# Kernel optimization log

Hardware: AMD Instinct MI355X
Metric: run time of the kernel (lower is better)

## Reference

```python
"""Two-layer hybrid bidirectional encoder trunk (interleaved token mixers, DeepNorm post-LN, adaLN conditioning).

Layer i uses token mixer (i mod 2): 0 -> 2-D neighbourhood attention over the 64-wide token grid,
1 -> grouped Fourier token mixing (real part of the 2-D DFT per channel group) + linear map.
Every layer is followed by a gated ConvFFN (depthwise width-3 centred conv before the activation).
Each sub-layer: u = x*(1+scale)+shift ; x <- LayerNorm(alpha*x + (1+gate)*f(u)), with shift/scale/gate
produced from the per-sequence conditioning vector c.

Inputs:  x (BATCH, SEQ, D_MODEL) float32, c (BATCH, D_MODEL) float32, plus parameters.
Output:  (BATCH, SEQ, D_MODEL).
"""
import jax, jax.numpy as jnp
from jax import lax
import numpy as np

D_MODEL = 1024
BATCH = 8
SEQ = 4096
DEPTH = 2

N_MIXERS = 2
GRID_W = 64
NA_HEADS = 16
NA_HEAD_DIM = D_MODEL // NA_HEADS
NA_WIN_ROWS = 8
NA_WIN_COLS = 16
FN_GROUPS = 8
FN_GROUP_DIM = D_MODEL // FN_GROUPS
D_FF = ((8 * D_MODEL // 3 + 127) // 128) * 128
CONV_W = 3
LN_EPS = 1e-5
ALPHA = (2.0 * DEPTH) ** 0.25
BETA = (8.0 * DEPTH) ** -0.25
N_NA_LAYERS = (DEPTH + 1) // 2
N_FN_LAYERS = DEPTH // 2


def layer_norm(x, g, b):
    xf = x.astype(jnp.float32)
    mu = jnp.mean(xf, axis=-1, keepdims=True)
    var = jnp.mean(jnp.square(xf - mu), axis=-1, keepdims=True)
    y = (xf - mu) * lax.rsqrt(var + LN_EPS)
    return (y * g.astype(jnp.float32) + b.astype(jnp.float32)).astype(x.dtype)


def neighborhood_attention(u, w_qkv, rpb, w_o):
    B, S, D = u.shape
    rows = S // GRID_W
    kr = min(NA_WIN_ROWS, rows)
    qkv = jnp.einsum('bsd,de->bse', u, w_qkv)
    q, k, v = jnp.split(qkv, 3, axis=-1)
    grid = lambda t: t.reshape(B, rows, GRID_W, NA_HEADS, NA_HEAD_DIM)
    q = grid(q) * (NA_HEAD_DIM ** -0.5)
    k = grid(k)
    v = grid(v)
    qcol = np.arange(GRID_W)
    col_start = np.clip(qcol - NA_WIN_COLS // 2, 0, GRID_W - NA_WIN_COLS)
    kcol = np.arange(GRID_W)
    col_in = (kcol[None, :] >= col_start[:, None]) & (kcol[None, :] < col_start[:, None] + NA_WIN_COLS)
    dc_idx = np.clip(kcol[None, :] - qcol[:, None] + NA_WIN_COLS - 1, 0, 2 * NA_WIN_COLS - 2)
    row_start = np.clip(np.arange(rows) - kr // 2, 0, rows - kr)
    col_mask = jnp.asarray(col_in)[None, None, :, None, :]

    def one_row(args):
        r, rs = args
        q_r = lax.dynamic_index_in_dim(q, r, axis=1, keepdims=False)
        k_b = lax.dynamic_slice_in_dim(k, rs, kr, axis=1)
        v_b = lax.dynamic_slice_in_dim(v, rs, kr, axis=1)
        s = jnp.einsum('bqhd,bikhd->bhqik', q_r, k_b, preferred_element_type=jnp.float32)
        dr_idx = rs + jnp.arange(kr) - r + NA_WIN_ROWS - 1
        bias = rpb[:, dr_idx[None, :, None], dc_idx[:, None, :]]
        s = s + bias[None].astype(jnp.float32)
        s = jnp.where(col_mask, s, -jnp.inf)
        p = jax.nn.softmax(s.reshape(B, NA_HEADS, GRID_W, kr * GRID_W), axis=-1)
        p = p.reshape(B, NA_HEADS, GRID_W, kr, GRID_W).astype(v_b.dtype)
        return jnp.einsum('bhqik,bikhd->bqhd', p, v_b)

    out = lax.map(one_row, (jnp.arange(rows, dtype=jnp.int32), jnp.asarray(row_start, dtype=jnp.int32)))
    out = jnp.transpose(out, (1, 0, 2, 3, 4)).reshape(B, S, D)
    return jnp.einsum('bsd,de->bse', out, w_o)


def fourier_mix(u, w_o):
    B, S, D = u.shape
    ug = u.astype(jnp.float32).reshape(B, S, FN_GROUPS, FN_GROUP_DIM)
    y = jnp.fft.fftn(ug, axes=(1, 3), norm='ortho').real
    y = y.reshape(B, S, D).astype(u.dtype)
    return jnp.einsum('bsd,de->bse', y, w_o)


def conv_ffn(u, w_up, conv_w, conv_b, w_down):
    S = u.shape[1]
    a, g = jnp.split(jnp.einsum('bsd,df->bsf', u, w_up), 2, axis=-1)
    half = CONV_W // 2
    ap = jnp.pad(a, ((0, 0), (half, half), (0, 0)))
    a = conv_b + sum(ap[:, j:j + S] * conv_w[j] for j in range(CONV_W))
    h = jax.nn.gelu(a) * g
    return jnp.einsum('bsf,fd->bsd', h, w_down)


def setup_inputs(seed: int = 0) -> dict:
    key = jax.random.key(seed)
    ks = jax.random.split(key, 20)
    D, F = D_MODEL, D_FF
    nrm = lambda k, shape, s: jax.random.normal(k, shape, jnp.float32) * s
    x = nrm(ks[0], (BATCH, SEQ, D), 1.0)
    c = nrm(ks[1], (BATCH, D), 1.0)
    ada_w = nrm(ks[2], (DEPTH, D, 6 * D), 0.1 * D ** -0.5)
    ada_b = nrm(ks[3], (DEPTH, 6 * D), 0.01)
    w_qk = nrm(ks[4], (N_NA_LAYERS, D, 2 * D), D ** -0.5)
    w_v = nrm(ks[5], (N_NA_LAYERS, D, D), BETA * D ** -0.5)
    na_w_qkv = jnp.concatenate([w_qk, w_v], axis=-1)
    na_rpb = nrm(ks[6], (N_NA_LAYERS, NA_HEADS, 2 * NA_WIN_ROWS - 1, 2 * NA_WIN_COLS - 1), 0.02)
    na_w_o = nrm(ks[7], (N_NA_LAYERS, D, D), BETA * D ** -0.5)
    fn_w_o = nrm(ks[8], (N_FN_LAYERS, D, D), BETA * D ** -0.5)
    ln1_g = 1.0 + nrm(ks[9], (DEPTH, D), 0.01)
    ln1_b = nrm(ks[10], (DEPTH, D), 0.01)
    ffn_w_up = nrm(ks[11], (DEPTH, D, 2 * F), BETA * D ** -0.5)
    ffn_conv_w = nrm(ks[12], (DEPTH, CONV_W, F), CONV_W ** -0.5)
    ffn_conv_b = nrm(ks[13], (DEPTH, F), 0.01)
    ffn_w_down = nrm(ks[14], (DEPTH, F, D), BETA * F ** -0.5)
    ln2_g = 1.0 + nrm(ks[15], (DEPTH, D), 0.01)
    ln2_b = nrm(ks[16], (DEPTH, D), 0.01)
    return {"x": x, "c": c, "ada_w": ada_w, "ada_b": ada_b,
            "na_w_qkv": na_w_qkv, "na_rpb": na_rpb, "na_w_o": na_w_o, "fn_w_o": fn_w_o,
            "ln1_g": ln1_g, "ln1_b": ln1_b,
            "ffn_w_up": ffn_w_up, "ffn_conv_w": ffn_conv_w, "ffn_conv_b": ffn_conv_b, "ffn_w_down": ffn_w_down,
            "ln2_g": ln2_g, "ln2_b": ln2_b}


def reference(x, c, ada_w, ada_b, na_w_qkv, na_rpb, na_w_o, fn_w_o, ln1_g, ln1_b,
              ffn_w_up, ffn_conv_w, ffn_conv_b, ffn_w_down, ln2_g, ln2_b):
    cs = jax.nn.silu(c)
    for i in range(DEPTH):
        mod = jnp.einsum('bd,de->be', cs, ada_w[i]) + ada_b[i]
        sh1, sc1, g1, sh2, sc2, g2 = jnp.split(mod[:, None, :], 6, axis=-1)
        u = x * (1.0 + sc1) + sh1
        j = i // N_MIXERS
        if i % N_MIXERS == 0:
            y = neighborhood_attention(u, na_w_qkv[j], na_rpb[j], na_w_o[j])
        else:
            y = fourier_mix(u, fn_w_o[j])
        x = layer_norm(ALPHA * x + (1.0 + g1) * y, ln1_g[i], ln1_b[i])
        u = x * (1.0 + sc2) + sh2
        y = conv_ffn(u, ffn_w_up[i], ffn_conv_w[i], ffn_conv_b[i], ffn_w_down[i])
        x = layer_norm(ALPHA * x + (1.0 + g2) * y, ln2_g[i], ln2_b[i])
    return x
```

## Files before the change

### kernel.hip

```cpp
#include <hip/hip_runtime.h>
#include <hip/hip_cooperative_groups.h>
#include <cstdio>
#include <cstdint>
namespace cg = cooperative_groups;

#ifndef MK_ONE_LAUNCH
#define MK_ONE_LAUNCH 1
#endif

namespace pg8 {
#define PG8_LAS __attribute__((address_space(3)))
typedef _Float16 h16;
typedef _Float16 h16x8 __attribute__((ext_vector_type(8)));
typedef _Float16 h16x2 __attribute__((ext_vector_type(2)));
typedef float f32x4 __attribute__((ext_vector_type(4)));
typedef float f32x2 __attribute__((ext_vector_type(2)));
typedef unsigned u32x4 __attribute__((ext_vector_type(4)));
typedef unsigned u32x2 __attribute__((ext_vector_type(2)));
constexpr int BM = 256, BK = 64, HALF = 128, HTB = HALF * BK * 2  , STAGE_BYTES = 8 * HTB, NXCD = 8, WGM = 8;

__host__ __device__ __forceinline__ int lds_byte(int r, int c) { const int st = (r >> 4) * 2 + (c >> 5), rr = r & 15, cc = c & 31, ob = rr * 64 + cc * 2; return st * 1024 + (ob ^ (((ob >> 9) & 1) << 5)); }
__host__ __device__ __forceinline__ void stage_rc(int b, int& R, int& C) { const int st = b / 1024, sb = b % 1024, swz = sb ^ (((sb >> 9) & 1) << 5); R = (st >> 1) * 16 + swz / 64; C = (st & 1) * 32 + (swz % 64) / 2; }
__host__ __device__ __forceinline__ int perm32(int rho) { const int n = rho >> 4, i = rho & 15; return 8 * (i >> 2) + 4 * n + (i & 3); }

// ... 2 lines not shown

struct StaticOrder {
    int nM, nN, nwg, G, c;
    __host__ __device__ void init(int M, int N, int G_, int c_) { nM = M / BM; nN = N / BM; nwg = nM * nN; G = G_; c = c_; }
    __host__ __device__ bool next(int i, Unit& u) const {
        const long L = (long)i * G + c; if (L >= nwg) return false;
        int wgid = (int)L; { const int q = nwg / NXCD, r = nwg % NXCD, xcd = wgid % NXCD, off = wgid / NXCD; wgid = (xcd < r ? xcd * (q + 1) : r * (q + 1) + (xcd - r) * q) + off; }
        const int nig = WGM * nN, gid = wgid / nig, fm = gid * WGM, gsz = (nM - fm) < WGM ? (nM - fm) : WGM;
        u.pm = fm + ((wgid % nig) % gsz); u.pn = (wgid % nig) / gsz; return true;
    }
    __device__ __forceinline__ void a_ready(const Unit&) const {}
    __device__ __forceinline__ void done(const Unit&) const {}
};

__device__ __forceinline__ unsigned pk_h2(float lo, float hi) { h16x2 v; v.x = (h16)lo; v.y = (h16)hi; return __builtin_bit_cast(unsigned, v); }


struct EpiH16 {
    static constexpr bool PERM = true, AFTER_DRAIN = false;
    h16* O; int ldc; int split_cols; size_t split_stride; int scale_cols; float scale;
    __device__ __forceinline__ void operator()(const f32x4 (&acc)[2][2][4][2], const Unit& u, int wr, int wc, int fr, int fq) const {
        const int row0 = u.pm * BM + wr * 64 + fr; int colt = u.pn * BM; h16* base = O;
        const float sc = (colt < scale_cols) ? scale : 1.f;
        if (split_cols) { const int t = colt / split_cols; base += (size_t)t * split_stride; colt -= t * split_cols; }
        const int col0 = colt + wc * 32 + 8 * fq;
#pragma unroll
        for (int ai = 0; ai < 2; ++ai)
#pragma unroll
            for (int m = 0; m < 4; ++m) { h16* rowp = base + (size_t)(row0 + ai * HALF + m * 16) * ldc + col0;
#pragma unroll
                for (int bj = 0; bj < 2; ++bj) { const f32x4 v0 = acc[ai][bj][m][0] * sc, v1 = acc[ai][bj][m][1] * sc;
                    u32x4 w; w.x = pk_h2(v0[0], v0[1]); w.y = pk_h2(v0[2], v0[3]); w.z = pk_h2(v1[0], v1[1]); w.w = pk_h2(v1[2], v1[3]);
                    *(u32x4*)(rowp + bj * HALF) = w; } }
    }
};

struct EpiF1 {
    static constexpr bool PERM = true, AFTER_DRAIN = false;
    h16* PQT;
    __device__ __forceinline__ void operator()(const f32x4 (&acc)[2][2][4][2], const Unit& u, int wr, int wc, int fr, int fq) const {
        const int b = u.pn >> 4, s0 = (u.pn & 15) * 256 + wc * 32 + 8 * fq;
#pragma unroll
        for (int ai = 0; ai < 2; ++ai)
#pragma unroll
            for (int m = 0; m < 4; ++m) { h16* rowp = PQT + (size_t)(b * 1024 + u.pm * 128 + wr * 64 + m * 16 + fr) * 8192 + ai * 4096 + s0;
#pragma unroll
                for (int bj = 0; bj < 2; ++bj) { const f32x4 v0 = acc[ai][bj][m][0], v1 = acc[ai][bj][m][1];
                    u32x4 w; w.x = pk_h2(v0[0], v0[1]); w.y = pk_h2(v0[2], v0[3]); w.z = pk_h2(v1[0], v1[1]); w.w = pk_h2(v1[2], v1[3]);
                    *(u32x4*)(rowp + bj * HALF) = w; } }
    }
};

struct EpiRes {
    static constexpr bool PERM = false, AFTER_DRAIN = false;
    const float* res; const float* stats; const float* gam; const float* bet; const float* gate; float* out;
    __device__ __forceinline__ void operator()(const f32x4 (&acc)[2][2][4][2], const Unit& u, int wr, int wc, int fr, int fq) const {
        const int b = u.pm >> 4; const float ALPHA = 1.41421356237f;
#pragma unroll
        for (int bj = 0; bj < 2; ++bj)
#pragma unroll
            for (int n = 0; n < 2; ++n) {
                const int col = u.pn * BM + bj * HALF + wc * 32 + n * 16 + 4 * fq;
                const f32x4 gt = *(const f32x4*)(gate + b * 6144 + col) + 1.0f;
                f32x4 gm = (f32x4){1.f, 1.f, 1.f, 1.f}, bt = (f32x4){0.f, 0.f, 0.f, 0.f};
                if (stats) { gm = *(const f32x4*)(gam + col); bt = *(const f32x4*)(bet + col); }
#pragma unroll
                for (int ai = 0; ai < 2; ++ai)
#pragma unroll
                    for (int m = 0; m < 4; ++m) {
                        const int row = u.pm * BM + ai * HALF + wr * 64 + m * 16 + fr;
                        f32x4 r = *(const f32x4*)(res + (size_t)row * 1024 + col);
                        if (stats) { const f32x2 st = *(const f32x2*)(stats + 2 * row); r = (r - st.x) * st.y * gm + bt; }
                        const f32x4 o = r * ALPHA + gt * acc[ai][bj][m][n];
                        *(f32x4*)(out + (size_t)row * 1024 + col) = o;
                    }
            }
    }
};

__device__ __forceinline__ float dpp_prev(float old, float src) {
    return __builtin_bit_cast(float, __builtin_amdgcn_update_dpp(__builtin_bit_cast(int, old), __builtin_bit_cast(int, src), 0x111, 0xf, 0xf, false)); }
__device__ __forceinline__ float dpp_next(float old, float src) {
    return __builtin_bit_cast(float, __builtin_amdgcn_update_dpp(__builtin_bit_cast(int, old), __builtin_bit_cast(int, src), 0x101, 0xf, 0xf, false)); }
__device__ __forceinline__ float dpp_ror1(float src) {
    return __builtin_bit_cast(float, __builtin_amdgcn_update_dpp(0, __builtin_bit_cast(int, src), 0x121, 0xf, 0xf, false)); }
__device__ __forceinline__ float dpp_ror15(float src) {
    return __builtin_bit_cast(float, __builtin_amdgcn_update_dpp(0, __builtin_bit_cast(int, src), 0x12f, 0xf, 0xf, false)); }
__device__ __forceinline__ float gelu_tanh(float v) {
    const float y = v + 0.044715f * v * v * v;
    const float e = __builtin_amdgcn_exp2f(-2.302208198f * y);
    return v * __builtin_amdgcn_rcpf(1.0f + e);
}

struct EpiUp {
    static constexpr bool PERM = true, AFTER_DRAIN = false;
    const float* cw; const float* cb; h16* H; float* edge;
    __device__ __forceinline__ void operator()(const f32x4 (&acc)[2][2][4][2], const Unit& u, int wr, int wc, int fr, int fq) const {
        const int f0 = u.pn * 128 + wc * 32 + 8 * fq;
        f32x4 w0[2], w1[2], w2[2], bb[2];
#pragma unroll
        for (int n = 0; n < 2; ++n) { w0[n] = *(const f32x4*)(cw + f0 + 4 * n); w1[n] = *(const f32x4*)(cw + 2816 + f0 + 4 * n); w2[n] = *(const f32x4*)(cw + 2 * 2816 + f0 + 4 * n); bb[n] = *(const f32x4*)(cb + f0 + 4 * n); }
#pragma unroll
        for (int ai = 0; ai < 2; ++ai) {
            const int blk = u.pm * 4 + ai * 2 + wr;
            float* eb = edge + (size_t)blk * 6 * 2816 + f0;
#pragma unroll
            for (int m = 0; m < 4; ++m) {
                unsigned pk[4];
#pragma unroll
                for (int n = 0; n < 2; ++n) {
                    const f32x4 a = acc[ai][0][m][n], g = acc[ai][1][m][n];
                    f32x4 hv;
#pragma unroll
                    for (int j = 0; j < 4; ++j) {
                        const float po = (m > 0) ? dpp_ror1(acc[ai][0][m > 0 ? m - 1 : 0][n][j]) : 0.f;
                        const float no = (m < 3) ? dpp_ror15(acc[ai][0][m < 3 ? m + 1 : 3][n][j]) : 0.f;
                        const float p = dpp_prev(po, a[j]), q = dpp_next(no, a[j]);
                        const float v = bb[n][j] + w0[n][j] * p + w1[n][j] * a[j] + w2[n][j] * q;
                        hv[j] = gelu_tanh(v) * g[j];
                    }
                    pk[2 * n] = pk_h2(hv[0], hv[1]); pk[2 * n + 1] = pk_h2(hv[2], hv[3]);
                    if (m == 0) { if (fr == 0) { *(f32x4*)(eb + 0 * 2816 + 4 * n) = a; *(f32x4*)(eb + 4 * 2816 + 4 * n) = g; } if (fr == 1) *(f32x4*)(eb + 1 * 2816 + 4 * n) = a; }
                    if (m == 3) { if (fr == 14) *(f32x4*)(eb + 2 * 2816 + 4 * n) = a; if (fr == 15) { *(f32x4*)(eb + 3 * 2816 + 4 * n) = a; *(f32x4*)(eb + 5 * 2816 + 4 * n) = g; } }
                }
                const int row = u.pm * BM + ai * HALF + wr * 64 + m * 16 + fr;
                u32x4 w; w.x = pk[0]; w.y = pk[1]; w.z = pk[2]; w.w = pk[3];
                *(u32x4*)(H + (size_t)row * 2816 + f0) = w;
            }
        }
// ... 87 lines not shown
            PG8_BAR; PG8_WAIT_L(0); PG8_MMA(1, 0, At, B0); PG8_BAR; PG8_SCHED;
            PG8_STAGE(PG8_SB(1, 1), b3 + hstepB, voffB);
            PG8_WAIT_V(6); PG8_BAR; PG8_MMA(1, 1, At, B1); PG8_BAR;
            }
        }
        if constexpr (ALIGN_EPI) { if (wr == 0) PG8_BAR; }
        if constexpr (!Epi::AFTER_DRAIN) { E(acc, cur, wr, wc, fr, fq); S.done(cur); }
        if (!has_next) break;
#pragma unroll
        for (int a = 0; a < 2; ++a)
#pragma unroll
            for (int b = 0; b < 2; ++b)
#pragma unroll
                for (int m = 0; m < 4; ++m)
#pragma unroll
                    for (int n = 0; n < 2; ++n) acc[a][b][m][n] = (f32x4){0.f, 0.f, 0.f, 0.f};
        cur = nxt; cA = nA; cB = nB; ++ui;
        if constexpr (ALIGN_EPI) { if (wr == 1) PG8_BAR; }
    }
    PG8_WAIT_V(0);
    if constexpr (!ALIGN_EPI) { if (wr == 0) PG8_BAR; }
    PG8_BAR;
    if constexpr (Epi::AFTER_DRAIN) { E.fused(acc, cur, wr, wc, fr, fq, lds, wid, lane); S.done(cur); }
#undef PG8_SA
#undef PG8_SB
#undef PG8_STAGE
#undef PG8_LDA
#undef PG8_LDB
#undef PG8_MMA
#undef PG8_WAIT_V
#undef PG8_WAIT_L
#undef PG8_BAR
#undef PG8_SCHED
}
}

using pg8::h16; using pg8::h16x8; using pg8::f32x4; using pg8::f32x2; using pg8::u32x4; using pg8::u32x2; using pg8::pk_h2;
#define LAS __attribute__((address_space(3)))
constexpr int NWAVES = 8;
constexpr int D = 1024, BATCH = 8, SEQ = 4096, M = BATCH * SEQ, FF = 2816, NH = 16, HD = 64;
constexpr float LN_EPS = 1e-5f;
constexpr size_t MiB = 1u << 20;
constexpr size_t WS_MOD = 0;
constexpr size_t WS_STATS = 1 * MiB;
constexpr size_t WS_DFT128 = 1 * MiB + 512 * 1024;
constexpr size_t WS_BAR = 1 * MiB + 768 * 1024;
constexpr size_t WS_WQK = 2 * MiB, WS_WV = 6 * MiB, WS_WO = 8 * MiB, WS_FWO = 10 * MiB, WS_WUP0 = 12 * MiB, WS_WUP1 = 23 * MiB, WS_WDN0 = 34 * MiB, WS_WDN1 = 34 * MiB + 5632 * 1024, WS_EDGE = 46 * MiB;
constexpr size_t WS_U = 80 * MiB, WS_ZA = 144 * MiB, WS_BIG = 272 * MiB, WS_END = 464 * MiB;
constexpr size_t WS_QK = WS_BIG, WS_VT = WS_BIG + 128 * MiB, WS_H = WS_BIG, WS_PQT = WS_BIG, WS_F = WS_BIG + 128 * MiB;
static_assert(WS_WDN1 + 5632 * 1024 <= WS_EDGE && WS_EDGE + (size_t)512 * 6 * 2816 * 4 <= WS_U, "ws map");
constexpr int LDS_BYTES = 152 * 1024;
constexpr int ATT_K_OFF = 0, ATT_V_OFF = 73728, ATT_VSTRIDE = 1160, ATT_B_OFF = ATT_V_OFF + 64 * ATT_VSTRIDE;
static_assert(ATT_B_OFF + 2048 <= LDS_BYTES, "lds map");
constexpr int N_PHASES = 18;
#define PROBE_MASK 0
#define PROBE_SYNC 0

struct Args { const float* in[16]; float* out; unsigned char* ws; int ph_lo, ph_hi, coop, pad; };

__device__ __forceinline__ float wave_sum(float v) {
#pragma unroll
    for (int o = 1; o < 64; o <<= 1) v += __shfl_xor(v, o);
    return v;
}
__device__ __forceinline__ int clipi(int v, int lo, int hi) { return v < lo ? lo : (v > hi ? hi : v); }

template <int KIND>
__device__ __forceinline__ void p0_transpose_item(const float* W, int ldw, int col0, int K, int ncols, h16* WT, LAS float* scr, int item, int lane) {
    const int nblk = ncols / 32, kb = item / nblk, nb = item % nblk, k0 = 64 * kb, n0 = 32 * nb;
#pragma unroll 8
    for (int i = 0; i < 32; ++i) { const int kk = 2 * i + (lane >> 5); scr[kk * 33 + (lane & 31)] = W[(size_t)(k0 + kk) * ldw + col0 + n0 + (lane & 31)]; }
    asm volatile("s_waitcnt lgkmcnt(0)" ::: "memory");
    const int c = lane & 7;
#pragma unroll
    for (int j = 0; j < 4; ++j) { const int n = (lane >> 3) + 8 * j; const LAS float* s = scr + (8 * c) * 33 + n;
        u32x4 o; o.x = pk_h2(s[0 * 33], s[1 * 33]); o.y = pk_h2(s[2 * 33], s[3 * 33]); o.z = pk_h2(s[4 * 33], s[5 * 33]); o.w = pk_h2(s[6 * 33], s[7 * 33]);
        int dr = n0 + n;
        if (KIND == 1) { const int f = dr % FF, isg = dr / FF; dr = (f >> 7) * 256 + isg * 128 + (f & 127); }
        *(u32x4*)(WT + (size_t)dr * K + k0 + 8 * c) = o; }
    asm volatile("s_waitcnt lgkmcnt(0)" ::: "memory");
}

template <int MODE, bool PERMROWS = false>
__device__ __forceinline__ void ln_rows(const float* src, const float* gam, const float* bet, const float* modsh, const float* modsc, h16* U, float* stats, float* outf, int G, int wid, int lane) {
    const int gw = blockIdx.x * NWAVES + wid, NGW = G * NWAVES;
    f32x4 gm[4], bt[4];
    if (MODE != 0) {
#pragma unroll
        for (int j = 0; j < 4; ++j) { gm[j] = *((const f32x4*)gam + lane + 64 * j); bt[j] = *((const f32x4*)bet + lane + 64 * j); }
    }
    for (int row = gw; row < M; row += NGW) {
        const int b = row >> 12;
        const f32x4* xr = (const f32x4*)(src + (size_t)row * D) + lane;
        f32x4 v[4];
#pragma unroll
        for (int j = 0; j < 4; ++j) v[j] = xr[64 * j];
        if (MODE != 0) {
            float s = 0.f;
#pragma unroll
            for (int j = 0; j < 4; ++j) s += (v[j].x + v[j].y) + (v[j].z + v[j].w);
            const float mean = wave_sum(s) * (1.f / D); float s2 = 0.f;
#pragma unroll
            for (int j = 0; j < 4; ++j) { v[j] = v[j] - mean; s2 += (v[j].x * v[j].x + v[j].y * v[j].y) + (v[j].z * v[j].z + v[j].w * v[j].w); }
            const float rstd = 1.f / sqrtf(wave_sum(s2) * (1.f / D) + LN_EPS);
            if (MODE == 1 && lane == 0) *(f32x2*)(stats + 2 * row) = (f32x2){mean, rstd};
#pragma unroll
            for (int j = 0; j < 4; ++j) v[j] = v[j] * rstd * gm[j] + bt[j];
        }
        if (MODE == 2) {
            f32x4* o = (f32x4*)(outf + (size_t)row * D) + lane;
#pragma unroll
            for (int j = 0; j < 4; ++j) o[64 * j] = v[j];
        } else {
            const f32x4* sh = (const f32x4*)(modsh + b * 6144) + lane; const f32x4* sc = (const f32x4*)(modsc + b * 6144) + lane;
            const int urow = PERMROWS ? ((row & ~4095) | ((row & 63) << 6) | ((row >> 6) & 63)) : row;
            u32x2* o8 = (u32x2*)(U + (size_t)urow * D) + lane;
#pragma unroll
            for (int j = 0; j < 4; ++j) { const f32x4 t = v[j] * (sc[64 * j] + 1.0f) + sh[64 * j]; u32x2 w; w.x = pk_h2(t.x, t.y); w.y = pk_h2(t.z, t.w); o8[64 * j] = w; }
        }
    }
}

__device__ __forceinline__ void ffn_fixup(const float* edge, const float* cw, const float* cb, h16* H, int G) {
    const int total = 512 * 2 * (FF / 4);
    int tid = threadIdx.x; asm volatile("" : "+v"(tid));
    for (int it = blockIdx.x * 512 + tid; it < total; it += G * 512) {
        const int f4 = it % (FF / 4), rest = it / (FF / 4), which = rest & 1, blk = rest >> 1, f = 4 * f4;
        const float* eb = edge + (size_t)blk * 6 * FF + f;
        f32x4 p, a, q, g; const f32x4 z4 = (f32x4){0.f, 0.f, 0.f, 0.f};
        if (which == 0) { p = ((blk & 63) == 0) ? z4 : *(const f32x4*)(eb - 6 * FF + 3 * FF); a = *(const f32x4*)(eb); q = *(const f32x4*)(eb + FF); g = *(const f32x4*)(eb + 4 * FF); }
        else { p = *(const f32x4*)(eb + 2 * FF); a = *(const f32x4*)(eb + 3 * FF); q = ((blk & 63) == 63) ? z4 : *(const f32x4*)(eb + 6 * FF); g = *(const f32x4*)(eb + 5 * FF); }
        const f32x4 w0 = *(const f32x4*)(cw + f), w1 = *(const f32x4*)(cw + FF + f), w2 = *(const f32x4*)(cw + 2 * FF + f), bb = *(const f32x4*)(cb + f);
        const f32x4 v = bb + w0 * p + w1 * a + w2 * q;
        const int row = blk * 64 + (which ? 63 : 0);
        u32x2 w; w.x = pk_h2(pg8::gelu_tanh(v.x) * g.x, pg8::gelu_tanh(v.y) * g.y); w.y = pk_h2(pg8::gelu_tanh(v.z) * g.z, pg8::gelu_tanh(v.w) * g.w);
        *(u32x2*)(H + (size_t)row * FF + f) = w;
    }
}

__device__ __forceinline__ void attn_stage_row(LAS unsigned char* Kl, LAS unsigned char* Vl, int row, int st_tok, int st_ch, const u32x4& kv, const u32x4& vv) {
    const int slot = row % 9;
    *(LAS u32x4*)(Kl + slot * 8192 + st_tok * 128 + ((st_ch ^ ((st_tok >> 1) & 7)) * 16)) = kv;
    LAS u32x2* p = (LAS u32x2*)(Vl + st_tok * ATT_VSTRIDE + slot * 128 + st_ch * 16); p[0] = (u32x2){vv.x, vv.y}; p[1] = (u32x2){vv.z, vv.w};
}
__device__ __forceinline__ void attn_phase(LAS unsigned char* lds, const h16* QK, const h16* VT, const float* rpb, h16* AO, int G, int tid, int wid, int lane) {
    LAS unsigned char* Kl = lds + ATT_K_OFF; LAS unsigned char* Vl = lds + ATT_V_OFF; LAS float* Bl = (LAS float*)(lds + ATT_B_OFF);
    const int l15 = lane & 15, fq = lane >> 4, qcb = wid & 3, qro = wid >> 2;
    const int cq = qcb * 16 + l15, cs = clipi(cq - 8, 0, 48);
    const int st_tok = tid >> 3, st_ch = tid & 7;
    const float L2E = 1.44269504089f;
    for (int run = blockIdx.x; run < 256; run += G) {
        const int bh = run >> 1, b = bh >> 4, h = bh & 15, rp0 = (run & 1) * 16;
        const h16* kbase = QK + (size_t)(b * SEQ + st_tok) * 2048 + 1024 + h * 64 + st_ch * 8;
        const h16* vbase = VT + (size_t)(h * 64 + st_tok) * M + b * SEQ + st_ch * 8;
        const h16* qbase = QK + (size_t)(b * SEQ + cq) * 2048 + h * 64 + fq * 8;
        __syncthreads();
        if (tid < 465) Bl[tid] = rpb[h * 465 + tid];
        int prev_uhi;
        {   const int r0 = 2 * rp0, ulo = clipi(r0 - 4, 0, 56), uhi = clipi(r0 - 3, 0, 56) + 7;
#pragma unroll 3
            for (int row = ulo; row <= uhi; ++row) { const u32x4 kv = *(const u32x4*)(kbase + (size_t)row * 64 * 2048), vv = *(const u32x4*)(vbase + row * 64); attn_stage_row(Kl, Vl, row, st_tok, st_ch, kv, vv); }
            prev_uhi = uhi; }
        h16x8 nq0 = *(const h16x8*)(qbase + (size_t)(2 * rp0 + qro) * 64 * 2048), nq1 = *(const h16x8*)(qbase + (size_t)(2 * rp0 + qro) * 64 * 2048 + 32);
        u32x4 nk[2], nv[2]; int nrow0 = 0, nnew = 0;
#pragma unroll 1
        for (int sidx = 0; sidx < 16; ++sidx) {
            const int rp = rp0 + sidx, r0 = 2 * rp;
            if (sidx > 0) { __syncthreads();
                if (nnew > 0) attn_stage_row(Kl, Vl, nrow0, st_tok, st_ch, nk[0], nv[0]);
                if (nnew > 1) attn_stage_row(Kl, Vl, nrow0 + 1, st_tok, st_ch, nk[1], nv[1]); }
            __syncthreads();
            const h16x8 q0 = nq0, q1 = nq1;
            if (sidx + 1 < 16) {
                const int n_r0 = r0 + 2, n_uhi = clipi(n_r0 - 3, 0, 56) + 7;
                nrow0 = prev_uhi + 1; nnew = n_uhi - prev_uhi; prev_uhi = n_uhi;
                if (nnew > 0) { nk[0] = *(const u32x4*)(kbase + (size_t)nrow0 * 64 * 2048); nv[0] = *(const u32x4*)(vbase + nrow0 * 64); }
                if (nnew > 1) { nk[1] = *(const u32x4*)(kbase + (size_t)(nrow0 + 1) * 64 * 2048); nv[1] = *(const u32x4*)(vbase + (nrow0 + 1) * 64); }
                nq0 = *(const h16x8*)(qbase + (size_t)(n_r0 + qro) * 64 * 2048); nq1 = *(const h16x8*)(qbase + (size_t)(n_r0 + qro) * 64 * 2048 + 32);
            }
            const int qr = r0 + qro, rs = clipi(qr - 4, 0, 56);
// ... 182 lines not shown
#pragma unroll
            for (int ct = 0; ct < 4; ++ct)
#pragma unroll
                for (int j = 0; j < 4; ++j) { const int c = 16 * ct + 4 * kq + j; const f32x2 t = TW[(c * p) & 4095];
                    const float tr = aR[ct][j], ti = aI[ct][j];
                    tpR[ct >> 1][4 * (ct & 1) + j] = (h16)(tr * t.x + ti * t.y); tpI[ct >> 1][4 * (ct & 1) + j] = (h16)(ti * t.x - tr * t.y); }
#pragma unroll
            for (int qt = 0; qt < 4; ++qt) {
                f32x4 d = (f32x4){0.f, 0.f, 0.f, 0.f};
                const LAS h16x8* ph = (const LAS h16x8*)(PhL + ((qt * 4) * 64 + lane) * 16);
                d = __builtin_amdgcn_mfma_f32_16x16x32_f16(tpR[0], ph[0], d, 0, 0, 0);
                d = __builtin_amdgcn_mfma_f32_16x16x32_f16(tpR[1], ph[64], d, 0, 0, 0);
                d = __builtin_amdgcn_mfma_f32_16x16x32_f16(tpI[0], ph[128], d, 0, 0, 0);
                d = __builtin_amdgcn_mfma_f32_16x16x32_f16(tpI[1], ph[192], d, 0, 0, 0);
                u32x2 w; w.x = pk_h2(d[0], d[1]); w.y = pk_h2(d[2], d[3]);
                *(LAS u32x2*)(Ol + (wid * 64 + 16 * qt + n) * DF_OUT_ROW + (16 * pt + 4 * kq) * 2) = w;
            }
            asm volatile("" ::: "memory");
        }
        __syncthreads();
        {
            h16* yb = Y + (size_t)(b * SEQ) * D + (cb & 127) * 8;
#pragma unroll
            for (int r = 0; r < 8; ++r) {
                const int k = tid + 512 * r, q = k >> 6, p = k & 63;
                unsigned short hv[8];
#pragma unroll
                for (int w = 0; w < 8; ++w) hv[w] = *(const LAS unsigned short*)(Ol + (w * 64 + q) * DF_OUT_ROW + p * 2);
                u32x4 o; o.x = hv[0] | ((unsigned)hv[1] << 16); o.y = hv[2] | ((unsigned)hv[3] << 16); o.z = hv[4] | ((unsigned)hv[5] << 16); o.w = hv[6] | ((unsigned)hv[7] << 16);
                *(u32x4*)(yb + (size_t)k * D) = o;
            }
        }
        __syncthreads();
    }
}

__global__ void __launch_bounds__(NWAVES * 64, 2) mega_fwd(Args args) {
    extern __shared__ __attribute__((aligned(16))) unsigned char lds_raw[];
    LAS unsigned char* lds = (LAS unsigned char*)lds_raw;
    cg::grid_group grid = cg::this_grid();
    const int G = gridDim.x;
#define PHASE_IDS int tid = threadIdx.x; asm volatile("" : "+v"(tid)); const int lane = tid & 63, wid = __builtin_amdgcn_readfirstlane(tid >> 6); (void)lane; (void)wid;
    unsigned char* ws = args.ws;
    const float* x = args.in[0]; const float* cvec = args.in[1]; const float* ada_w = args.in[2]; const float* ada_b = args.in[3];
    const float* w_qkv = args.in[4]; const float* rpb = args.in[5]; const float* na_wo = args.in[6]; const float* fn_wo = args.in[7];
    const float* ln1_g = args.in[8]; const float* ln1_b = args.in[9]; const float* w_up = args.in[10]; const float* conv_w = args.in[11];
    const float* conv_b = args.in[12]; const float* w_down = args.in[13]; const float* ln2_g = args.in[14]; const float* ln2_b = args.in[15];
    float* out = args.out;
    float* mod = (float*)(ws + WS_MOD); float* stats = (float*)(ws + WS_STATS);
    h16* DFT128 = (h16*)(ws + WS_DFT128);
    h16* Wqk_t = (h16*)(ws + WS_WQK); h16* Wv_t = (h16*)(ws + WS_WV); h16* Wo_t = (h16*)(ws + WS_WO); h16* Fwo_t = (h16*)(ws + WS_FWO);
    h16* Wup0 = (h16*)(ws + WS_WUP0); h16* Wup1 = (h16*)(ws + WS_WUP1); h16* Wdn0 = (h16*)(ws + WS_WDN0); h16* Wdn1 = (h16*)(ws + WS_WDN1);
    float* edge = (float*)(ws + WS_EDGE);
    h16* U = (h16*)(ws + WS_U); float* ZA = (float*)(ws + WS_ZA);
    h16* QKb = (h16*)(ws + WS_QK); h16* VTb = (h16*)(ws + WS_VT); h16* Hb = (h16*)(ws + WS_H); h16* PQT = (h16*)(ws + WS_PQT);

    const int lo = args.ph_lo, hi = args.ph_hi;
    unsigned* barw = (unsigned*)(ws + WS_BAR);
    volatile LAS unsigned* bst = (volatile LAS unsigned*)(lds + LDS_BYTES - 16);
    if (args.coop) {
        if (blockIdx.x == 0) for (int i = threadIdx.x; i < XCD_BAR_WORDS; i += NWAVES * 64) barw[i] = 0u;
        if (threadIdx.x < 2) bst[threadIdx.x] = 0u;
        __syncthreads();
    }
    XcdBarrier xbar; xbar.bar = barw; xbar.x = 0; xbar.st = bst;
#define IN(k) (lo <= (k) && (k) < hi)
#define SEAM(k) do { if (IN(k) && IN((k) + 1)) { xcd_barrier(xbar); if (PROBE_SYNC) xcd_barrier(xbar); } } while (0)
#define REPS(k) _Pragma("unroll 1") for (int rep_ = 0; rep_ < ((PROBE_MASK >> (k)) & 1) + 1; ++rep_)
    const size_t T1K = (size_t)256 * 1024 * 2;

    if (IN(0)) REPS(0) { PHASE_IDS
        LAS float* scr = (LAS float*)(lds + wid * 8448);
        const int gw = blockIdx.x * NWAVES + wid, NGW = G * NWAVES;
        constexpr int I_QK = 16 * 64, I_V = 16 * 32, I_O = 16 * 32, I_UP = 16 * 176, I_DN = 44 * 32;
        constexpr int NITEMS = I_QK + I_V + 2 * I_O + 2 * I_UP + 2 * I_DN;
        for (int it = gw; it < NITEMS; it += NGW) {
            int r = it;
            if (r < I_QK) { p0_transpose_item<0>(w_qkv, 3072, 0, 1024, 2048, Wqk_t, scr, r, lane); continue; } r -= I_QK;
            if (r < I_V) { p0_transpose_item<0>(w_qkv, 3072, 2048, 1024, 1024, Wv_t, scr, r, lane); continue; } r -= I_V;
            if (r < I_O) { p0_transpose_item<0>(na_wo, 1024, 0, 1024, 1024, Wo_t, scr, r, lane); continue; } r -= I_O;
            if (r < I_O) { p0_transpose_item<0>(fn_wo, 1024, 0, 1024, 1024, Fwo_t, scr, r, lane); continue; } r -= I_O;
            if (r < I_UP) { p0_transpose_item<1>(w_up, 5632, 0, 1024, 5632, Wup0, scr, r, lane); continue; } r -= I_UP;
            if (r < I_UP) { p0_transpose_item<1>(w_up + (size_t)1024 * 5632, 5632, 0, 1024, 5632, Wup1, scr, r, lane); continue; } r -= I_UP;
            if (r < I_DN) { p0_transpose_item<0>(w_down, 1024, 0, 2816, 1024, Wdn0, scr, r, lane); continue; } r -= I_DN;
            p0_transpose_item<0>(w_down + (size_t)2816 * 1024, 1024, 0, 2816, 1024, Wdn1, scr, r, lane);
        }
        for (int e = blockIdx.x * 512 + tid; e < 256 * 128; e += G * 512) {
            const int row = e >> 7, c = e & 127, ri = row >> 7, m = row & 127; const float ph = (float)((m * c) & 127) * (1.0f / 128.0f);
            const float v = (ri ? -__builtin_amdgcn_sinf(ph) : __builtin_amdgcn_cosf(ph)) * 0.08838834764831845f;
            DFT128[e] = (h16)v;
        }
        __syncthreads();
        LAS float* cs = (LAS float*)(lds + 80 * 1024);
        LAS float* red = (LAS float*)(lds + 112 * 1024);
        if (blockIdx.x < 192) {
            for (int i = tid; i < 8 * 1024; i += 512) { const float v = cvec[i]; cs[i] = v / (1.0f + __expf(-v)); }
            __syncthreads();
            for (int it = blockIdx.x; it < 192; it += G) {
                const int li = it / 96, e0 = (it % 96) * 64;
                const float* wp = ada_w + (size_t)li * 1024 * 6144 + (size_t)(wid * 128) * 6144 + e0 + lane;
                float a[8];
#pragma unroll
                for (int b = 0; b < 8; ++b) a[b] = 0.f;
#pragma unroll 8
                for (int d = 0; d < 128; ++d) { const float w = wp[(size_t)d * 6144];
#pragma unroll
                    for (int b = 0; b < 8; ++b) a[b] += w * cs[b * 1024 + wid * 128 + d]; }
#pragma unroll
                for (int b = 0; b < 8; ++b) red[(wid * 8 + b) * 64 + lane] = a[b];
                __syncthreads();
                { const int b = tid >> 6, col = tid & 63; float s = ada_b[li * 6144 + e0 + col];
#pragma unroll
                  for (int w = 0; w < 8; ++w) s += red[(w * 8 + b) * 64 + col];
                  mod[(size_t)(li * 8 + b) * 6144 + e0 + col] = s; }
                __syncthreads();
            }
        }
    }
    if (IN(0) && IN(1)) { grid.sync(); xbar = xcd_barrier_post(barw, bst); }
    const float* mod0 = mod; const float* mod1 = mod + 8 * 6144;

    if (IN(1)) REPS(1) { PHASE_IDS ln_rows<0>(x, nullptr, nullptr, mod0 + 0 * 1024, mod0 + 1 * 1024, U, nullptr, nullptr, G, wid, lane); }
    SEAM(1);
    if (IN(2)) REPS(2) {
        { pg8::Gemm g{U, Wqk_t, 1024, 1024, 1024, T1K, T1K, 0}; pg8::StaticOrder S; S.init(M, 2048, G, (int)blockIdx.x);
          pg8::EpiH16 E{QKb, 2048, 0, 0, 1024, 0.125f};
          pg8::gemm_phase<pg8::EpiH16, pg8::StaticOrder, true, true>(lds, g, S, E); }
        { pg8::Gemm g{Wv_t, U, 1024, 1024, 1024, T1K, T1K, 0}; pg8::StaticOrder S; S.init(1024, M, G, (int)blockIdx.x);
          pg8::EpiH16 E{VTb, M, 0, 0, 0, 1.f};
          pg8::gemm_phase<pg8::EpiH16, pg8::StaticOrder, true, true>(lds, g, S, E); }
    }
    SEAM(2);
    if (IN(3)) REPS(3) { PHASE_IDS attn_phase(lds, QKb, VTb, rpb, U, G, tid, wid, lane); }
    SEAM(3);
    if (IN(4)) REPS(4) { pg8::Gemm g{U, Wo_t, 1024, 1024, 1024, T1K, T1K, 0}; pg8::StaticOrder S; S.init(M, 1024, G, (int)blockIdx.x);
        pg8::EpiRes E{x, nullptr, nullptr, nullptr, mod0 + 2 * 1024, ZA};
        pg8::gemm_phase<pg8::EpiRes, pg8::StaticOrder, true, true>(lds, g, S, E); }
    SEAM(4);
#pragma unroll
    for (int L = 0; L < 2; ++L) {
        const int pb = (L == 0) ? 5 : 13;
        const float* modL = L ? mod1 : mod0;
        if (IN(pb)) REPS(pb) { PHASE_IDS ln_rows<1>(ZA, ln1_g + L * 1024, ln1_b + L * 1024, modL + 3 * 1024, modL + 4 * 1024, U, stats, nullptr, G, wid, lane); }
        SEAM(pb);
        if (IN(pb + 1)) REPS(pb + 1) { pg8::Gemm g{U, L ? Wup1 : Wup0, 1024, 1024, 1024, T1K, T1K, 0}; pg8::StaticOrder S; S.init(M, 2 * FF, G, (int)blockIdx.x);
            pg8::EpiUp E{conv_w + (size_t)L * 3 * FF, conv_b + L * FF, Hb, edge};
            pg8::gemm_phase<pg8::EpiUp, pg8::StaticOrder, true, true>(lds, g, S, E); }
        SEAM(pb + 1);
        if (IN(pb + 2)) REPS(pb + 2) ffn_fixup(edge, conv_w + (size_t)L * 3 * FF, conv_b + L * FF, Hb, G);
        SEAM(pb + 2);
        if (IN(pb + 3)) REPS(pb + 3) { pg8::Gemm g{Hb, L ? Wdn1 : Wdn0, FF, FF, FF, (size_t)256 * FF * 2, (size_t)256 * FF * 2, 0}; pg8::StaticOrder S; S.init(M, 1024, G, (int)blockIdx.x);
            pg8::EpiRes E{ZA, stats, ln1_g + L * 1024, ln1_b + L * 1024, modL + 5 * 1024, out};
            pg8::gemm_phase<pg8::EpiRes, pg8::StaticOrder, true, true>(lds, g, S, E); }
        SEAM(pb + 3);
        if (L == 0) {
            if (IN(9)) REPS(9) { PHASE_IDS
                ln_rows<1, true>(out, ln2_g, ln2_b, mod1 + 0 * 1024, mod1 + 1 * 1024, U, stats, nullptr, G, wid, lane);
            }
            SEAM(9);
            if (IN(10)) REPS(10) { int k128 = 128; asm volatile("" : "+s"(k128)); pg8::Gemm g{DFT128, U, 128, 1024, k128, 0, T1K, 256}; pg8::StaticOrder S; S.init(8 * 256, M, G, (int)blockIdx.x);
                pg8::EpiF1 E{PQT};
                pg8::gemm_phase<pg8::EpiF1, pg8::StaticOrder, true, true>(lds, g, S, E); }
            SEAM(10);
            if (IN(11)) REPS(11) { PHASE_IDS dft2d_phase(lds, PQT, U, G, tid, wid, lane); }
            SEAM(11);
            if (IN(12)) REPS(12) { pg8::Gemm g{U, Fwo_t, 1024, 1024, 1024, T1K, T1K, 0}; pg8::StaticOrder S; S.init(M, 1024, G, (int)blockIdx.x);
                pg8::EpiRes E{out, stats, ln2_g, ln2_b, mod1 + 2 * 1024, ZA};
                pg8::gemm_phase<pg8::EpiRes, pg8::StaticOrder, true, true>(lds, g, S, E); }
            SEAM(12);
        }
    }
    if (IN(17)) REPS(17) { PHASE_IDS ln_rows<2>(out, ln2_g + 1024, ln2_b + 1024, nullptr, nullptr, nullptr, nullptr, out, G, wid, lane); }
#undef IN
#undef SEAM
}

extern "C" void kernel_launch(void* const* d_in, const int* in_sizes, int n_in, void* d_out, int out_size, void* d_ws, size_t ws_size, hipStream_t stream) {
    static int grid = 0;
    if (grid == 0) {
        if (n_in != 16 || out_size != M * D || ws_size < WS_END) { fprintf(stderr, "kernel_launch: unexpected shapes (n_in %d out %d ws %zu)\n", n_in, out_size, ws_size); grid = -1; return; }
        int dev = 0, cus = 0, per_cu = 0;
        hipGetDevice(&dev); hipDeviceGetAttribute(&cus, hipDeviceAttributeMultiprocessorCount, dev);
        if (hipFuncSetAttribute((const void*)mega_fwd, hipFuncAttributeMaxDynamicSharedMemorySize, LDS_BYTES) != hipSuccess) { fprintf(stderr, "kernel_launch: hipFuncSetAttribute failed\n"); grid = -1; return; }
        if (hipOccupancyMaxActiveBlocksPerMultiprocessor(&per_cu, (const void*)mega_fwd, NWAVES * 64, LDS_BYTES) != hipSuccess || per_cu < 1) { fprintf(stderr, "kernel_launch: occupancy query says %d\n", per_cu); per_cu = 1; }
        (void)hipGetLastError();
        grid = cus;
        fprintf(stderr, "kernel_launch: grid %d (cus %d, per_cu %d)\n", grid, cus, per_cu);
    }
    if (grid < 0) return;
    Args a{};
    for (int i = 0; i < 16; ++i) a.in[i] = (const float*)d_in[i];
    a.out = (float*)d_out; a.ws = (unsigned char*)d_ws;
#if MK_ONE_LAUNCH
    a.ph_lo = 0; a.ph_hi = N_PHASES; a.coop = 1;
    void* kargs[] = {&a};
    hipError_t e = hipLaunchCooperativeKernel((const void*)mega_fwd, dim3(grid), dim3(NWAVES * 64), kargs, LDS_BYTES, stream);
    if (e != hipSuccess) fprintf(stderr, "cooperative launch failed: %s (grid %d)\n", hipGetErrorString(e), grid);
#else
    for (int p = 0; p < N_PHASES; ++p) { a.ph_lo = p; a.ph_hi = p + 1; a.coop = 0;
        hipLaunchKernelGGL(mega_fwd, dim3(grid), dim3(NWAVES * 64), LDS_BYTES, stream, a); }
#endif
}
```

Baseline: 2.208 ms.

## Store residual intermediates in fp16 and fuse FFN conv fixup into down-projection phase

The pre-LayerNorm residual buffers (ZA/ZB) now hold fp16 instead of fp32, so both the residual epilogue and the LayerNorm row passes read and write half the bytes, using 8-wide vector accesses. The separate FFN conv-edge fixup phase is removed: each block fixes up the rows of its own down-projection tiles just before running that GEMM, which saves one grid-wide barrier per layer (18 to 16 phases). The DFT table is now built with sincospi. Keeping the residual path in fp16 costs precision, and the per-tile fixup is serialised inside the GEMM phase.

```diff
diff --git a/kernel.hip b/kernel.hip
--- a/kernel.hip
+++ b/kernel.hip
@@ -78,29 +78,32 @@
 };
 
 struct EpiRes {
-    static constexpr bool PERM = false, AFTER_DRAIN = false;
-    const float* res; const float* stats; const float* gam; const float* bet; const float* gate; float* out;
+    static constexpr bool PERM = true, AFTER_DRAIN = false;
+    const float* resx; const h16* resz; const float* stats; const float* gam; const float* bet; const float* gate; h16* out;
     __device__ __forceinline__ void operator()(const f32x4 (&acc)[2][2][4][2], const Unit& u, int wr, int wc, int fr, int fq) const {
         const int b = u.pm >> 4; const float ALPHA = 1.41421356237f;
 #pragma unroll
-        for (int bj = 0; bj < 2; ++bj)
-#pragma unroll
-            for (int n = 0; n < 2; ++n) {
-                const int col = u.pn * BM + bj * HALF + wc * 32 + n * 16 + 4 * fq;
-                const f32x4 gt = *(const f32x4*)(gate + b * 6144 + col) + 1.0f;
-                f32x4 gm = (f32x4){1.f, 1.f, 1.f, 1.f}, bt = (f32x4){0.f, 0.f, 0.f, 0.f};
-                if (stats) { gm = *(const f32x4*)(gam + col); bt = *(const f32x4*)(bet + col); }
-#pragma unroll
-                for (int ai = 0; ai < 2; ++ai)
-#pragma unroll
-                    for (int m = 0; m < 4; ++m) {
-                        const int row = u.pm * BM + ai * HALF + wr * 64 + m * 16 + fr;
-                        f32x4 r = *(const f32x4*)(res + (size_t)row * 1024 + col);
-                        if (stats) { const f32x2 st = *(const f32x2*)(stats + 2 * row); r = (r - st.x) * st.y * gm + bt; }
-                        const f32x4 o = r * ALPHA + gt * acc[ai][bj][m][n];
-                        *(f32x4*)(out + (size_t)row * 1024 + col) = o;
-                    }
-            }
+        for (int bj = 0; bj < 2; ++bj) {
+            const int col = u.pn * BM + bj * HALF + wc * 32 + 8 * fq;
+            f32x4 gt[2], gm[2], bt[2];
+#pragma unroll
+            for (int n = 0; n < 2; ++n) { gt[n] = *(const f32x4*)(gate + b * 6144 + col + 4 * n) + 1.0f;
+                if (resz) { gm[n] = *(const f32x4*)(gam + col + 4 * n); bt[n] = *(const f32x4*)(bet + col + 4 * n); } else { gm[n] = (f32x4){1.f, 1.f, 1.f, 1.f}; bt[n] = (f32x4){0.f, 0.f, 0.f, 0.f}; } }
+#pragma unroll
+            for (int ai = 0; ai < 2; ++ai)
+#pragma unroll
+                for (int m = 0; m < 4; ++m) {
+                    const int row = u.pm * BM + ai * HALF + wr * 64 + m * 16 + fr;
+                    f32x4 r0, r1;
+                    if (resz) { const h16x8 z = *(const h16x8*)(resz + (size_t)row * 1024 + col); const f32x2 st = *(const f32x2*)(stats + 2 * row);
+                        r0 = (f32x4){(float)z[0], (float)z[1], (float)z[2], (float)z[3]}; r1 = (f32x4){(float)z[4], (float)z[5], (float)z[6], (float)z[7]};
+                        r0 = (r0 - st.x) * st.y * gm[0] + bt[0]; r1 = (r1 - st.x) * st.y * gm[1] + bt[1]; }
+                    else { r0 = *(const f32x4*)(resx + (size_t)row * 1024 + col); r1 = *(const f32x4*)(resx + (size_t)row * 1024 + col + 4); }
+                    const f32x4 o0 = r0 * ALPHA + gt[0] * acc[ai][bj][m][0], o1 = r1 * ALPHA + gt[1] * acc[ai][bj][m][1];
+                    u32x4 w; w.x = pk_h2(o0[0], o0[1]); w.y = pk_h2(o0[2], o0[3]); w.z = pk_h2(o1[0], o1[1]); w.w = pk_h2(o1[2], o1[3]);
+                    *(u32x4*)(out + (size_t)row * 1024 + col) = w;
+                }
+        }
     }
 };
 
@@ -294,7 +297,7 @@
 constexpr int LDS_BYTES = 152 * 1024;
 constexpr int ATT_K_OFF = 0, ATT_V_OFF = 73728, ATT_VSTRIDE = 1160, ATT_B_OFF = ATT_V_OFF + 64 * ATT_VSTRIDE;
 static_assert(ATT_B_OFF + 2048 <= LDS_BYTES, "lds map");
-constexpr int N_PHASES = 18;
+constexpr int N_PHASES = 16;
 #define PROBE_MASK 0
 #define PROBE_SYNC 0
 
@@ -324,50 +327,66 @@
 }
 
 template <int MODE, bool PERMROWS = false>
-__device__ __forceinline__ void ln_rows(const float* src, const float* gam, const float* bet, const float* modsh, const float* modsc, h16* U, float* stats, float* outf, int G, int wid, int lane) {
+__device__ __forceinline__ void ln_rows(const float* srcx, const h16* srcz, const float* gam, const float* bet, const float* modsh, const float* modsc, h16* U, float* stats, float* outf, int G, int wid, int lane) {
     const int gw = blockIdx.x * NWAVES + wid, NGW = G * NWAVES;
-    f32x4 gm[4], bt[4];
+    f32x4 gm[2][2], bt[2][2];
     if (MODE != 0) {
 #pragma unroll
-        for (int j = 0; j < 4; ++j) { gm[j] = *((const f32x4*)gam + lane + 64 * j); bt[j] = *((const f32x4*)bet + lane + 64 * j); }
+        for (int j = 0; j < 2; ++j)
+#pragma unroll
+            for (int q = 0; q < 2; ++q) { gm[j][q] = *(const f32x4*)(gam + 8 * lane + 512 * j + 4 * q); bt[j][q] = *(const f32x4*)(bet + 8 * lane + 512 * j + 4 * q); }
     }
     for (int row = gw; row < M; row += NGW) {
         const int b = row >> 12;
-        const f32x4* xr = (const f32x4*)(src + (size_t)row * D) + lane;
-        f32x4 v[4];
-#pragma unroll
-        for (int j = 0; j < 4; ++j) v[j] = xr[64 * j];
-        if (MODE != 0) {
+        f32x4 v[2][2];
+        if (MODE == 0) {
+#pragma unroll
+            for (int j = 0; j < 2; ++j)
+#pragma unroll
+                for (int q = 0; q < 2; ++q) v[j][q] = *(const f32x4*)(srcx + (size_t)row * D + 8 * lane + 512 * j + 4 * q);
+        } else {
+#pragma unroll
+            for (int j = 0; j < 2; ++j) { const h16x8 z = *(const h16x8*)(srcz + (size_t)row * D + 8 * lane + 512 * j);
+                v[j][0] = (f32x4){(float)z[0], (float)z[1], (float)z[2], (float)z[3]}; v[j][1] = (f32x4){(float)z[4], (float)z[5], (float)z[6], (float)z[7]}; }
             float s = 0.f;
 #pragma unroll
-            for (int j = 0; j < 4; ++j) s += (v[j].x + v[j].y) + (v[j].z + v[j].w);
+            for (int j = 0; j < 2; ++j)
+#pragma unroll
+                for (int q = 0; q < 2; ++q) s += (v[j][q].x + v[j][q].y) + (v[j][q].z + v[j][q].w);
             const float mean = wave_sum(s) * (1.f / D); float s2 = 0.f;
 #pragma unroll
-            for (int j = 0; j < 4; ++j) { v[j] = v[j] - mean; s2 += (v[j].x * v[j].x + v[j].y * v[j].y) + (v[j].z * v[j].z + v[j].w * v[j].w); }
+            for (int j = 0; j < 2; ++j)
+#pragma unroll
+                for (int q = 0; q < 2; ++q) { v[j][q] = v[j][q] - mean; s2 += (v[j][q].x * v[j][q].x + v[j][q].y * v[j][q].y) + (v[j][q].z * v[j][q].z + v[j][q].w * v[j][q].w); }
             const float rstd = 1.f / sqrtf(wave_sum(s2) * (1.f / D) + LN_EPS);
             if (MODE == 1 && lane == 0) *(f32x2*)(stats + 2 * row) = (f32x2){mean, rstd};
 #pragma unroll
-            for (int j = 0; j < 4; ++j) v[j] = v[j] * rstd * gm[j] + bt[j];
+            for (int j = 0; j < 2; ++j)
+#pragma unroll
+                for (int q = 0; q < 2; ++q) v[j][q] = v[j][q] * rstd * gm[j][q] + bt[j][q];
         }
         if (MODE == 2) {
-            f32x4* o = (f32x4*)(outf + (size_t)row * D) + lane;
-#pragma unroll
-            for (int j = 0; j < 4; ++j) o[64 * j] = v[j];
+#pragma unroll
+            for (int j = 0; j < 2; ++j)
+#pragma unroll
+                for (int q = 0; q < 2; ++q) *(f32x4*)(outf + (size_t)row * D + 8 * lane + 512 * j + 4 * q) = v[j][q];
         } else {
-            const f32x4* sh = (const f32x4*)(modsh + b * 6144) + lane; const f32x4* sc = (const f32x4*)(modsc + b * 6144) + lane;
             const int urow = PERMROWS ? ((row & ~4095) | ((row & 63) << 6) | ((row >> 6) & 63)) : row;
-            u32x2* o8 = (u32x2*)(U + (size_t)urow * D) + lane;
-#pragma unroll
-            for (int j = 0; j < 4; ++j) { const f32x4 t = v[j] * (sc[64 * j] + 1.0f) + sh[64 * j]; u32x2 w; w.x = pk_h2(t.x, t.y); w.y = pk_h2(t.z, t.w); o8[64 * j] = w; }
-        }
-    }
-}
-
-__device__ __forceinline__ void ffn_fixup(const float* edge, const float* cw, const float* cb, h16* H, int G) {
-    const int total = 512 * 2 * (FF / 4);
-    int tid = threadIdx.x; asm volatile("" : "+v"(tid));
-    for (int it = blockIdx.x * 512 + tid; it < total; it += G * 512) {
-        const int f4 = it % (FF / 4), rest = it / (FF / 4), which = rest & 1, blk = rest >> 1, f = 4 * f4;
+#pragma unroll
+            for (int j = 0; j < 2; ++j) {
+                const float* shp = modsh + b * 6144 + 8 * lane + 512 * j; const float* scp = modsc + b * 6144 + 8 * lane + 512 * j;
+                const f32x4 t0 = v[j][0] * (*(const f32x4*)scp + 1.0f) + *(const f32x4*)shp, t1 = v[j][1] * (*(const f32x4*)(scp + 4) + 1.0f) + *(const f32x4*)(shp + 4);
+                u32x4 w; w.x = pk_h2(t0.x, t0.y); w.y = pk_h2(t0.z, t0.w); w.z = pk_h2(t1.x, t1.y); w.w = pk_h2(t1.z, t1.w);
+                *(u32x4*)(U + (size_t)urow * D + 8 * lane + 512 * j) = w;
+            }
+        }
+    }
+}
+
+__device__ __forceinline__ void ffn_fixup_tile(const float* edge, const float* cw, const float* cb, h16* H, int pm, int tid) {
+    const int total = 4 * 2 * (FF / 4);
+    for (int it = tid; it < total; it += NWAVES * 64) {
+        const int f4 = it % (FF / 4), rest = it / (FF / 4), which = rest & 1, blk = pm * 4 + (rest >> 1), f = 4 * f4;
         const float* eb = edge + (size_t)blk * 6 * FF + f;
         f32x4 p, a, q, g; const f32x4 z4 = (f32x4){0.f, 0.f, 0.f, 0.f};
         if (which == 0) { p = ((blk & 63) == 0) ? z4 : *(const f32x4*)(eb - 6 * FF + 3 * FF); a = *(const f32x4*)(eb); q = *(const f32x4*)(eb + FF); g = *(const f32x4*)(eb + 4 * FF); }
@@ -656,7 +675,7 @@
     h16* Wqk_t = (h16*)(ws + WS_WQK); h16* Wv_t = (h16*)(ws + WS_WV); h16* Wo_t = (h16*)(ws + WS_WO); h16* Fwo_t = (h16*)(ws + WS_FWO);
     h16* Wup0 = (h16*)(ws + WS_WUP0); h16* Wup1 = (h16*)(ws + WS_WUP1); h16* Wdn0 = (h16*)(ws + WS_WDN0); h16* Wdn1 = (h16*)(ws + WS_WDN1);
     float* edge = (float*)(ws + WS_EDGE);
-    h16* U = (h16*)(ws + WS_U); float* ZA = (float*)(ws + WS_ZA);
+    h16* U = (h16*)(ws + WS_U); h16* ZA = (h16*)(ws + WS_ZA); h16* ZB = (h16*)(ws + WS_ZA + 64 * MiB);
     h16* QKb = (h16*)(ws + WS_QK); h16* VTb = (h16*)(ws + WS_VT); h16* Hb = (h16*)(ws + WS_H); h16* PQT = (h16*)(ws + WS_PQT);
 
     const int lo = args.ph_lo, hi = args.ph_hi;
@@ -690,8 +709,8 @@
             p0_transpose_item<0>(w_down + (size_t)2816 * 1024, 1024, 0, 2816, 1024, Wdn1, scr, r, lane);
         }
         for (int e = blockIdx.x * 512 + tid; e < 256 * 128; e += G * 512) {
-            const int row = e >> 7, c = e & 127, ri = row >> 7, m = row & 127; const float ph = (float)((m * c) & 127) * (1.0f / 128.0f);
-            const float v = (ri ? -__builtin_amdgcn_sinf(ph) : __builtin_amdgcn_cosf(ph)) * 0.08838834764831845f;
+            const int row = e >> 7, c = e & 127, ri = row >> 7, m = row & 127; float sn, cs; sincospif((float)((m * c) & 127) * (1.0f / 64.0f), &sn, &cs);
+            const float v = (ri ? -sn : cs) * 0.08838834764831845f;
             DFT128[e] = (h16)v;
         }
         __syncthreads();
@@ -724,7 +743,7 @@
     if (IN(0) && IN(1)) { grid.sync(); xbar = xcd_barrier_post(barw, bst); }
     const float* mod0 = mod; const float* mod1 = mod + 8 * 6144;
 
-    if (IN(1)) REPS(1) { PHASE_IDS ln_rows<0>(x, nullptr, nullptr, mod0 + 0 * 1024, mod0 + 1 * 1024, U, nullptr, nullptr, G, wid, lane); }
+    if (IN(1)) REPS(1) { PHASE_IDS ln_rows<0>(x, nullptr, nullptr, nullptr, mod0 + 0 * 1024, mod0 + 1 * 1024, U, nullptr, nullptr, G, wid, lane); }
     SEAM(1);
     if (IN(2)) REPS(2) {
         { pg8::Gemm g{U, Wqk_t, 1024, 1024, 1024, T1K, T1K, 0}; pg8::StaticOrder S; S.init(M, 2048, G, (int)blockIdx.x);
@@ -738,43 +757,44 @@
     if (IN(3)) REPS(3) { PHASE_IDS attn_phase(lds, QKb, VTb, rpb, U, G, tid, wid, lane); }
     SEAM(3);
     if (IN(4)) REPS(4) { pg8::Gemm g{U, Wo_t, 1024, 1024, 1024, T1K, T1K, 0}; pg8::StaticOrder S; S.init(M, 1024, G, (int)blockIdx.x);
-        pg8::EpiRes E{x, nullptr, nullptr, nullptr, mod0 + 2 * 1024, ZA};
+        pg8::EpiRes E{x, nullptr, nullptr, nullptr, nullptr, mod0 + 2 * 1024, ZA};
         pg8::gemm_phase<pg8::EpiRes, pg8::StaticOrder, true, true>(lds, g, S, E); }
     SEAM(4);
 #pragma unroll
     for (int L = 0; L < 2; ++L) {
-        const int pb = (L == 0) ? 5 : 13;
+        const int pb = (L == 0) ? 5 : 12;
         const float* modL = L ? mod1 : mod0;
-        if (IN(pb)) REPS(pb) { PHASE_IDS ln_rows<1>(ZA, ln1_g + L * 1024, ln1_b + L * 1024, modL + 3 * 1024, modL + 4 * 1024, U, stats, nullptr, G, wid, lane); }
+        if (IN(pb)) REPS(pb) { PHASE_IDS ln_rows<1>(nullptr, ZA, ln1_g + L * 1024, ln1_b + L * 1024, modL + 3 * 1024, modL + 4 * 1024, U, stats, nullptr, G, wid, lane); }
         SEAM(pb);
         if (IN(pb + 1)) REPS(pb + 1) { pg8::Gemm g{U, L ? Wup1 : Wup0, 1024, 1024, 1024, T1K, T1K, 0}; pg8::StaticOrder S; S.init(M, 2 * FF, G, (int)blockIdx.x);
             pg8::EpiUp E{conv_w + (size_t)L * 3 * FF, conv_b + L * FF, Hb, edge};
             pg8::gemm_phase<pg8::EpiUp, pg8::StaticOrder, true, true>(lds, g, S, E); }
         SEAM(pb + 1);
-        if (IN(pb + 2)) REPS(pb + 2) ffn_fixup(edge, conv_w + (size_t)L * 3 * FF, conv_b + L * FF, Hb, G);
+        if (IN(pb + 2)) REPS(pb + 2) { pg8::Gemm g{Hb, L ? Wdn1 : Wdn0, FF, FF, FF, (size_t)256 * FF * 2, (size_t)256 * FF * 2, 0}; pg8::StaticOrder S; S.init(M, 1024, G, (int)blockIdx.x);
+            { int tid_ = threadIdx.x; asm volatile("" : "+v"(tid_)); pg8::Unit fu; int prev_pm = -1;
+              for (int i = 0; S.next(i, fu); ++i) { if (fu.pm != prev_pm) ffn_fixup_tile(edge, conv_w + (size_t)L * 3 * FF, conv_b + L * FF, Hb, fu.pm, tid_); prev_pm = fu.pm; }
+              asm volatile("s_waitcnt vmcnt(0)" ::: "memory"); __syncthreads(); }
+            pg8::EpiRes E{nullptr, ZA, stats, ln1_g + L * 1024, ln1_b + L * 1024, modL + 5 * 1024, ZB};
+            pg8::gemm_phase<pg8::EpiRes, pg8::StaticOrder, true, true>(lds, g, S, E); }
         SEAM(pb + 2);
-        if (IN(pb + 3)) REPS(pb + 3) { pg8::Gemm g{Hb, L ? Wdn1 : Wdn0, FF, FF, FF, (size_t)256 * FF * 2, (size_t)256 * FF * 2, 0}; pg8::StaticOrder S; S.init(M, 1024, G, (int)blockIdx.x);
-            pg8::EpiRes E{ZA, stats, ln1_g + L * 1024, ln1_b + L * 1024, modL + 5 * 1024, out};
-            pg8::gemm_phase<pg8::EpiRes, pg8::StaticOrder, true, true>(lds, g, S, E); }
-        SEAM(pb + 3);
         if (L == 0) {
-            if (IN(9)) REPS(9) { PHASE_IDS
-                ln_rows<1, true>(out, ln2_g, ln2_b, mod1 + 0 * 1024, mod1 + 1 * 1024, U, stats, nullptr, G, wid, lane);
-            }
-            SEAM(9);
-            if (IN(10)) REPS(10) { int k128 = 128; asm volatile("" : "+s"(k128)); pg8::Gemm g{DFT128, U, 128, 1024, k128, 0, T1K, 256}; pg8::StaticOrder S; S.init(8 * 256, M, G, (int)blockIdx.x);
+            if (IN(8)) REPS(8) { PHASE_IDS
+                ln_rows<1, true>(nullptr, ZB, ln2_g, ln2_b, mod1 + 0 * 1024, mod1 + 1 * 1024, U, stats, nullptr, G, wid, lane);
+            }
+            SEAM(8);
+            if (IN(9)) REPS(9) { int k128 = 128; asm volatile("" : "+s"(k128)); pg8::Gemm g{DFT128, U, 128, 1024, k128, 0, T1K, 256}; pg8::StaticOrder S; S.init(8 * 256, M, G, (int)blockIdx.x);
                 pg8::EpiF1 E{PQT};
                 pg8::gemm_phase<pg8::EpiF1, pg8::StaticOrder, true, true>(lds, g, S, E); }
+            SEAM(9);
+            if (IN(10)) REPS(10) { PHASE_IDS dft2d_phase(lds, PQT, U, G, tid, wid, lane); }
             SEAM(10);
-            if (IN(11)) REPS(11) { PHASE_IDS dft2d_phase(lds, PQT, U, G, tid, wid, lane); }
+            if (IN(11)) REPS(11) { pg8::Gemm g{U, Fwo_t, 1024, 1024, 1024, T1K, T1K, 0}; pg8::StaticOrder S; S.init(M, 1024, G, (int)blockIdx.x);
+                pg8::EpiRes E{nullptr, ZB, stats, ln2_g, ln2_b, mod1 + 2 * 1024, ZA};
+                pg8::gemm_phase<pg8::EpiRes, pg8::StaticOrder, true, true>(lds, g, S, E); }
             SEAM(11);
-            if (IN(12)) REPS(12) { pg8::Gemm g{U, Fwo_t, 1024, 1024, 1024, T1K, T1K, 0}; pg8::StaticOrder S; S.init(M, 1024, G, (int)blockIdx.x);
-                pg8::EpiRes E{out, stats, ln2_g, ln2_b, mod1 + 2 * 1024, ZA};
-                pg8::gemm_phase<pg8::EpiRes, pg8::StaticOrder, true, true>(lds, g, S, E); }
-            SEAM(12);
-        }
-    }
-    if (IN(17)) REPS(17) { PHASE_IDS ln_rows<2>(out, ln2_g + 1024, ln2_b + 1024, nullptr, nullptr, nullptr, nullptr, out, G, wid, lane); }
+        }
+    }
+    if (IN(15)) REPS(15) { PHASE_IDS ln_rows<2>(nullptr, ZB, ln2_g + 1024, ln2_b + 1024, nullptr, nullptr, nullptr, nullptr, out, G, wid, lane); }
 #undef IN
 #undef SEAM
 }
```

After: 1.994 ms. 1.11x faster.
